# Kernel tuning notes

Measured on AMD Instinct MI355X. Metric: run time of the kernel, lower is better.

## Reference

```python
import math
import jax, jax.numpy as jnp
from jax import lax

D_MODEL = 1024
BATCH = 4
SEQ = 8192
DEPTH = 2

PLE_DIM = 256
N_EVEN = (DEPTH + 1) // 2
N_ODD = DEPTH // 2

DA_HEADS = 4
DA_HEAD_DIM = 64
DA_V_DIM = 2 * DA_HEAD_DIM
DA_QK_WIDTH = DA_HEADS * 2 * DA_HEAD_DIM
DA_WIDTH = DA_HEADS * DA_V_DIM

HG_HEADS = 4
HG_KDIM = 128
HG_VDIM = 128
HG_KWIDTH = HG_HEADS * HG_KDIM
HG_WIDTH = HG_HEADS * HG_VDIM
HG_CHUNK = 64

DL_HEADS = 16
DL_HEAD_DIM = D_MODEL // DL_HEADS
DL_PAIRS = ((128, 1), (512, 4), (2048, 16))

FFN_DIM = 4 * D_MODEL
ROPE_THETA = 500000.0
ROT_DIM = 64 // 4
ALPHA = (2 * DEPTH) ** 0.25
BETA = (8 * DEPTH) ** -0.25
LN_EPS = 1e-5
Q_BLOCK = 128


def layer_norm(x, g, b):
    xf = x.astype(jnp.float32)
    mu = jnp.mean(xf, -1, keepdims=True)
    var = jnp.mean(jnp.square(xf - mu), -1, keepdims=True)
    return ((xf - mu) * lax.rsqrt(var + LN_EPS) * g + b).astype(x.dtype)


def rms_norm(x, g):
    xf = x.astype(jnp.float32)
    return (xf * lax.rsqrt(jnp.mean(xf * xf, -1, keepdims=True) + LN_EPS) * g).astype(x.dtype)


def rope_tables(seq):
    inv = ROPE_THETA ** (-jnp.arange(0, ROT_DIM, 2, dtype=jnp.float32) / ROT_DIM)
    ang = jnp.arange(seq, dtype=jnp.float32)[:, None] * inv[None, :]
    return jnp.cos(ang), jnp.sin(ang)


def partial_rope(x, cos, sin):
    half = ROT_DIM // 2
    x1, x2, xp = x[..., :half], x[..., half:ROT_DIM], x[..., ROT_DIM:]
    c, s = cos.astype(x.dtype), sin.astype(x.dtype)
    return jnp.concatenate([x1 * c - x2 * s, x1 * s + x2 * c, xp], axis=-1)


def diff_attention(qa, ka, va, lam_params, sub_g, lam_init, cos, sin):
    B, S = qa.shape[:2]
    q = partial_rope(qa.transpose(0, 2, 3, 1, 4), cos, sin) * (DA_HEAD_DIM ** -0.5)
    k = partial_rope(ka.transpose(0, 2, 3, 1, 4), cos, sin)
    v = va.transpose(0, 2, 1, 3)
    lp = lam_params.astype(jnp.float32)
    lam = jnp.exp(jnp.sum(lp[0] * lp[1])) - jnp.exp(jnp.sum(lp[2] * lp[3])) + lam_init
    nb = S // Q_BLOCK
    qb = q.reshape(B, DA_HEADS, 2, nb, Q_BLOCK, DA_HEAD_DIM).transpose(3, 0, 1, 2, 4, 5)
    kpos = jnp.arange(S)

    def block(args):
        qi, i = args
        s = jnp.einsum('bhcqd,bhckd->bhcqk', qi, k).astype(jnp.float32)
        qpos = i * Q_BLOCK + jnp.arange(Q_BLOCK)
        s = jnp.where(kpos[None, :] <= qpos[:, None], s, -jnp.inf)
        pr = jax.nn.softmax(s, axis=-1)
        a = pr[:, :, 0] - lam * pr[:, :, 1]
        return jnp.einsum('bhqk,bhkd->bhqd', a.astype(v.dtype), v)

    o = lax.map(block, (qb, jnp.arange(nb)))
    o = o.transpose(1, 2, 0, 3, 4).reshape(B, DA_HEADS, S, DA_V_DIM)
    o = rms_norm(o, sub_g) * (1.0 - lam_init)
    return o.transpose(0, 2, 1, 3).reshape(B, S, DA_WIDTH)


def hgrn2(hq, hf, hi, hg, lb, out_g):
    B, S, H, dk = hq.shape
    dv = hi.shape[-1]
    f32 = jnp.float32
    q = jax.nn.silu(hq.astype(f32))
    f = lb + (1.0 - lb) * jax.nn.sigmoid(hf.astype(f32))
    kk = 1.0 - f
    logf = jnp.log(f)
    C = HG_CHUNK
    n = S // C

    def chunks(t):
        return t.reshape(B, n, C, H, t.shape[-1]).transpose(1, 0, 3, 2, 4)

    qc, kc, lc, vc = chunks(q), chunks(kk), chunks(logf), chunks(hi.astype(f32))
    b = jnp.cumsum(lc, axis=-2)
    b_last = b[..., C - 1:C, :]
    b_mid = b[..., C // 2 - 1:C // 2, :]
    a = jnp.einsum('nbhtk,nbhsk->nbhts', qc * jnp.exp(b - b_mid), kc * jnp.exp(b_mid - b))
    a = jnp.where(jnp.tril(jnp.ones((C, C), bool)), a, 0.0)
    o_intra = jnp.einsum('nbhts,nbhsv->nbhtv', a, vc)
    q_out = qc * jnp.exp(b)
    k_st = kc * jnp.exp(b_last - b)
    decay = jnp.exp(b_last[..., 0, :])

    def step(state, xs):
        qo, ks, vv, dc = xs
        o_inter = jnp.einsum('bhtk,bhkv->bhtv', qo, state)
        state = dc[..., None] * state + jnp.einsum('bhsk,bhsv->bhkv', ks, vv)
        return state, o_inter

    s0 = jnp.zeros((B, H, dk, dv), f32)
    _, o_inter = lax.scan(step, s0, (q_out, k_st, vc, decay))
    o = (o_intra + o_inter).transpose(1, 0, 3, 2, 4).reshape(B, S, H, dv)
    o = rms_norm(o, out_g) * jax.nn.silu(hg.astype(f32))
    return o.reshape(B, S, H * dv).astype(hi.dtype)


def even_mixer(x, w_in, w_out, lam_params, sub_g, lb, hg_g, lam_init, cos, sin):
    B, S, _ = x.shape
    h = x @ w_in
    sizes = (DA_QK_WIDTH, DA_QK_WIDTH, DA_WIDTH, HG_KWIDTH, HG_KWIDTH, HG_WIDTH, HG_WIDTH)
    cuts = [sum(sizes[:i + 1]) for i in range(len(sizes) - 1)]
    qa, ka, va, hq, hf, hi, hg = jnp.split(h, cuts, axis=-1)
    o_a = diff_attention(qa.reshape(B, S, DA_HEADS, 2, DA_HEAD_DIM),
                         ka.reshape(B, S, DA_HEADS, 2, DA_HEAD_DIM),
                         va.reshape(B, S, DA_HEADS, DA_V_DIM),
                         lam_params, sub_g, lam_init, cos, sin)
    o_b = hgrn2(hq.reshape(B, S, HG_HEADS, HG_KDIM), hf.reshape(B, S, HG_HEADS, HG_KDIM),
                hi.reshape(B, S, HG_HEADS, HG_VDIM), hg.reshape(B, S, HG_HEADS, HG_VDIM),
                lb.reshape(HG_HEADS, HG_KDIM), hg_g)
    return jnp.concatenate([o_a.astype(x.dtype), o_b.astype(x.dtype)], axis=-1) @ w_out


def dilated_branch(q, k, v, dil, span):
    B, H, S, hd = q.shape
    L = S // dil

    def to_res(t):
        return t.reshape(B, H, L, dil, hd).transpose(0, 1, 3, 2, 4)

    blk = span
    nb = -(-L // blk)
    pad = nb * blk - L

    def padl(t, front):
        return jnp.pad(t, ((0, 0), (0, 0), (0, 0), (front, pad), (0, 0)))

    qp = padl(to_res(q), 0).reshape(B, H, dil, nb, blk, hd)
    kp = padl(to_res(k), blk).reshape(B, H, dil, nb + 1, blk, hd)
    vp = padl(to_res(v), blk).reshape(B, H, dil, nb + 1, blk, hd)
    kw = jnp.concatenate([kp[:, :, :, :-1], kp[:, :, :, 1:]], axis=-2)
    vw = jnp.concatenate([vp[:, :, :, :-1], vp[:, :, :, 1:]], axis=-2)
    s = jnp.einsum('bhrnqd,bhrnkd->bhrnqk', qp, kw).astype(jnp.float32)
    a_idx = jnp.arange(blk)[:, None]
    c_idx = jnp.arange(2 * blk)[None, :]
    dist = blk + a_idx - c_idx
    key_idx = (jnp.arange(nb)[:, None, None] - 1) * blk + c_idx[None]
    valid = (dist >= 0)[None] & (dist <= span)[None] & (key_idx >= 0)
    s = jnp.where(valid, s, -jnp.inf)
    m = jnp.max(s, axis=-1, keepdims=True)
    e = jnp.exp(s - m)
    den = jnp.sum(e, axis=-1)
    o = jnp.einsum('bhrnqk,bhrnkd->bhrnqd', e.astype(v.dtype), vw) / den[..., None].astype(v.dtype)
    lse = m[..., 0] + jnp.log(den)
    o = o.reshape(B, H, dil, nb * blk, hd)[:, :, :, :L].transpose(0, 1, 3, 2, 4).reshape(B, H, S, hd)
    lse = lse.reshape(B, H, dil, nb * blk)[..., :L].transpose(0, 1, 3, 2).reshape(B, H, S)
    return o, lse


def odd_mixer(x, w_in, w_out, cos, sin):
    B, S, D = x.shape
    q, k, v = jnp.split(x @ w_in, 3, axis=-1)

    def heads(t):
        return t.reshape(B, S, DL_HEADS, DL_HEAD_DIM).transpose(0, 2, 1, 3)

    q = partial_rope(heads(q), cos, sin) * (DL_HEAD_DIM ** -0.5)
    k = partial_rope(heads(k), cos, sin)
    v = heads(v)
    outs, lses = [], []
    for (w, d) in DL_PAIRS:
        o, lse = dilated_branch(q, k, v, d, w // d)
        outs.append(o)
        lses.append(lse)
    wts = jax.nn.softmax(jnp.stack(lses, axis=0), axis=0)
    o = jnp.einsum('gbhs,gbhsd->bhsd', wts.astype(v.dtype), jnp.stack(outs, axis=0))
    return o.transpose(0, 2, 1, 3).reshape(B, S, D) @ w_out


def setup_inputs(seed: int = 0) -> dict:
    key = jax.random.key(seed)
    ks = jax.random.split(key, 20)
    f32 = jnp.float32

    def nrm(k, shape, s):
        return jax.random.normal(k, shape, f32) * s

    def gain(k, shape):
        return 1.0 + 0.02 * jax.random.normal(k, shape, f32)

    even_in = 2 * DA_QK_WIDTH + DA_WIDTH + 2 * HG_KWIDTH + 2 * HG_WIDTH
    return {
        "x": nrm(ks[0], (BATCH, SEQ, D_MODEL), 1.0),
        "p": nrm(ks[1], (DEPTH, BATCH, SEQ, PLE_DIM), 1.0),
        "ev_w_in": nrm(ks[2], (N_EVEN, D_MODEL, even_in), D_MODEL ** -0.5),
        "ev_w_out": nrm(ks[3], (N_EVEN, DA_WIDTH + HG_WIDTH, D_MODEL), BETA * (DA_WIDTH + HG_WIDTH) ** -0.5),
        "da_lambda": nrm(ks[4], (N_EVEN, 4, DA_HEAD_DIM), 0.1),
        "da_subln_g": gain(ks[5], (N_EVEN, DA_V_DIM)),
        "hg_lb_logits": nrm(ks[6], (N_EVEN + 1, HG_KWIDTH), 0.1),
        "hg_norm_g": gain(ks[7], (N_EVEN, HG_VDIM)),
        "od_w_in": nrm(ks[8], (N_ODD, D_MODEL, 3 * D_MODEL), D_MODEL ** -0.5),
        "od_w_out": nrm(ks[9], (N_ODD, D_MODEL, D_MODEL), BETA * D_MODEL ** -0.5),
        "ln1_g": gain(ks[10], (DEPTH, D_MODEL)),
        "ln1_b": nrm(ks[11], (DEPTH, D_MODEL), 0.02),
        "ffn_w1": nrm(ks[12], (DEPTH, D_MODEL, FFN_DIM), D_MODEL ** -0.5),
        "ffn_w2": nrm(ks[13], (DEPTH, FFN_DIM, D_MODEL), BETA * FFN_DIM ** -0.5),
        "ln2_g": gain(ks[14], (DEPTH, D_MODEL)),
        "ln2_b": nrm(ks[15], (DEPTH, D_MODEL), 0.02),
        "ple_w_proj": nrm(ks[16], (DEPTH, PLE_DIM, D_MODEL), PLE_DIM ** -0.5),
        "ple_w_gate": nrm(ks[17], (DEPTH, D_MODEL, D_MODEL), D_MODEL ** -0.5),
        "ple_norm_g": gain(ks[18], (DEPTH, D_MODEL)),
    }


def reference(x, p, ev_w_in, ev_w_out, da_lambda, da_subln_g, hg_lb_logits, hg_norm_g,
              od_w_in, od_w_out, ln1_g, ln1_b, ffn_w1, ffn_w2, ln2_g, ln2_b,
              ple_w_proj, ple_w_gate, ple_norm_g):
    S = x.shape[1]
    cos, sin = rope_tables(S)
    lb_all = jnp.cumsum(jax.nn.softmax(hg_lb_logits.astype(jnp.float32), axis=0), axis=0)
    for l in range(DEPTH):
        j = l // 2
        if l % 2 == 0:
            lam_init = 0.8 - 0.6 * math.exp(-0.3 * l)
            mix = even_mixer(x, ev_w_in[j], ev_w_out[j], da_lambda[j], da_subln_g[j],
                             lb_all[j], hg_norm_g[j], lam_init, cos, sin)
        else:
            mix = odd_mixer(x, od_w_in[j], od_w_out[j], cos, sin)
        x = layer_norm(ALPHA * x + mix, ln1_g[l], ln1_b[l])
        hdn = jnp.square(jax.nn.relu(x @ ffn_w1[l]))
        x = layer_norm(ALPHA * x + hdn @ ffn_w2[l], ln2_g[l], ln2_b[l])
        e = rms_norm(p[l] @ ple_w_proj[l], ple_norm_g[l])
        x = x + jax.nn.sigmoid(x @ ple_w_gate[l]) * e
    return x
```

## Files before the change

kernel.hip:

```cpp
#include <hip/hip_runtime.h>
#include <hip/hip_cooperative_groups.h>
#include <cstdio>
#include <cstdint>
namespace cg = cooperative_groups;
namespace pg8 {
#define PG8_LAS __attribute__((address_space(3)))
typedef unsigned short bf16_t;
typedef short bf16x8 __attribute__((ext_vector_type(8)));
typedef float f32x4 __attribute__((ext_vector_type(4)));
typedef unsigned u32x4 __attribute__((ext_vector_type(4)));
constexpr int BM = 256, BK = 64, HALF = 128, HTB = HALF * BK * 2  , STAGE_BYTES = 8 * HTB, NXCD = 8, WGM = 8;

__host__ __device__ __forceinline__ int lds_byte(int r, int c) { const int st = (r >> 4) * 2 + (c >> 5), rr = r & 15, cc = c & 31, ob = rr * 64 + cc * 2; return st * 1024 + (ob ^ (((ob >> 9) & 1) << 5)); }
__host__ __device__ __forceinline__ void stage_rc(int b, int& R, int& C) { const int st = b / 1024, sb = b % 1024, swz = sb ^ (((sb >> 9) & 1) << 5); R = (st >> 1) * 16 + swz / 64; C = (st & 1) * 32 + (swz % 64) / 2; }
__host__ __device__ __forceinline__ int perm32(int rho) { const int n = rho >> 4, i = rho & 15; return 8 * (i >> 2) + 4 * n + (i & 3); }

struct Unit { int pm, pn; };
struct Gemm { const bf16_t* A; const bf16_t* Bt; int M, N, K; };

struct StaticOrder {
    int nM, nN, nwg, G, c;
    __host__ __device__ void init(int M, int N, int G_, int c_) { nM = M / BM; nN = N / BM; nwg = nM * nN; G = G_; c = c_; }
    __host__ __device__ bool next(int i, Unit& u) const {
        const long L = (long)i * G + c; if (L >= nwg) return false;
// ... 547 lines not shown
constexpr size_t WS_BAR = 256 * 1024;
constexpr size_t WS_MISC = 512 * 1024;
constexpr size_t WS_CS = 1 * MiB;
constexpr size_t WS_WIN0 = 2 * MiB, WS_WOUT0 = 9 * MiB, WS_WIN1 = 11 * MiB, WS_WOUT1 = 17 * MiB, WS_W1 = 19 * MiB  , WS_W2 = 35 * MiB  , WS_WP = 51 * MiB  , WS_WG = 52 * MiB  ;
constexpr size_t WS_LSE = 56 * MiB;
constexpr size_t WS_XB = 64 * MiB, WS_MIX = 128 * MiB, WS_HB = 192 * MiB, WS_AUX = 448 * MiB, WS_END = 512 * MiB;
constexpr size_t WS_HGS = 416 * MiB, WS_HGD = 432 * MiB;
constexpr size_t WS_OB1 = 384 * MiB;
constexpr int LDS_BYTES = 147456;

__device__ __forceinline__ unsigned f2bf(float f) { unsigned u = __builtin_bit_cast(unsigned, f); return (u + 0x7fffu + ((u >> 16) & 1u)) >> 16; }
__device__ __forceinline__ unsigned pk2(float lo, float hi) { f32x2_t v = {lo, hi}; bf16x2_t b = __builtin_convertvector(v, bf16x2_t); return __builtin_bit_cast(unsigned, b); }
__device__ __forceinline__ float bf2f(unsigned v) { return __uint_as_float(v << 16); }
__device__ __forceinline__ float bflo(unsigned w) { return __uint_as_float(w << 16); }
__device__ __forceinline__ float bfhi(unsigned w) { return __uint_as_float(w & 0xffff0000u); }
__device__ __forceinline__ float shx(float v, int m, int lane) { return __builtin_bit_cast(float, __builtin_amdgcn_ds_bpermute((lane ^ m) << 2, __builtin_bit_cast(int, v))); }
__device__ __forceinline__ float wave_sum(float v, int lane) {
#pragma unroll
    for (int o = 1; o < 64; o <<= 1) v += shx(v, o, lane);
    return v;
}
__device__ __forceinline__ int crow(int reg, int h) { return (reg & 3) + 8 * (reg >> 2) + 4 * h; }
#define MFMA32(a, b, c) __builtin_amdgcn_mfma_f32_32x32x16_bf16((a), (b), (c), 0, 0, 0)
__device__ __forceinline__ bf16x8 pack8(const f32x16& x, int base) {
    v4u p; p.x = pk2(x[base], x[base + 1]); p.y = pk2(x[base + 2], x[base + 3]); p.z = pk2(x[base + 4], x[base + 5]); p.w = pk2(x[base + 6], x[base + 7]);
    return __builtin_bit_cast(bf16x8, p);
}
typedef short v4i16_t __attribute__((ext_vector_type(4)));
__device__ __forceinline__ s16x4 trrd(LAS unsigned char* p) { return __builtin_bit_cast(s16x4, __builtin_amdgcn_ds_read_tr16_b64_v4i16((LAS v4i16_t*)p)); }
__device__ __forceinline__ bf16x8 trfrag(LAS unsigned char* img, int pitch, int row_lo, int hi_delta, int col0, int lane) {
    const int i16 = lane & 15, q = i16 >> 2, p = i16 & 3, g16 = (lane >> 4) & 1;
    LAS unsigned char* a = img + (row_lo + q) * pitch + (col0 + 16 * g16 + 4 * p) * 2;
    const s16x4 lo = trrd(a), hi = trrd(a + hi_delta * pitch);
    return (bf16x8){lo[0], lo[1], lo[2], lo[3], hi[0], hi[1], hi[2], hi[3]};
}

struct Args {
    const float *x, *p, *ev_w_in, *ev_w_out, *da_lambda, *da_subln_g, *hg_lb_logits, *hg_norm_g, *od_w_in, *od_w_out, *ln1_g, *ln1_b, *ffn_w1, *ffn_w2, *ln2_g, *ln2_b, *ple_w_proj, *ple_w_gate, *ple_norm_g;
    float* out; unsigned char* ws;
};

__device__ __forceinline__ void p0_transpose_item(const float* W, int K, int N, u16* WT, LAS float* scr, int item, int lane, const float* gk = nullptr, const float* bk = nullptr, float* c1 = nullptr, float* c2 = nullptr) {
    const int nblk = N / 32, kb = item / nblk, nb = item % nblk, k0 = 64 * kb, n0 = 32 * nb;
#pragma unroll 8
    for (int i = 0; i < 32; ++i) { const int kk = 2 * i + (lane >> 5); scr[kk * 33 + (lane & 31)] = W[(size_t)(k0 + kk) * N + n0 + (lane & 31)]; }
    asm volatile("s_waitcnt lgkmcnt(0)" ::: "memory");
    const int c = lane & 7;
    float gs[8];
#pragma unroll
    for (int e = 0; e < 8; ++e) gs[e] = gk ? gk[k0 + 8 * c + e] : 1.f;
    if (gk) {
        const int n = lane & 31, kh = (lane >> 5) * 32; float s1 = 0.f, s2 = 0.f;
#pragma unroll 8
        for (int kk = 0; kk < 32; ++kk) { const float wv = scr[(kh + kk) * 33 + n]; s1 += gk[k0 + kh + kk] * wv; s2 += bk[k0 + kh + kk] * wv; }
        s1 += shx(s1, 32, lane); s2 += shx(s2, 32, lane);
        if (lane < 32) { atomicAdd(c1 + n0 + n, s1); atomicAdd(c2 + n0 + n, s2); }
    }
#pragma unroll
    for (int j = 0; j < 4; ++j) { const int n = (lane >> 3) + 8 * j; const LAS float* sp = scr + (8 * c) * 33 + n;
        v4u o; o.x = pk2(sp[0 * 33] * gs[0], sp[1 * 33] * gs[1]); o.y = pk2(sp[2 * 33] * gs[2], sp[3 * 33] * gs[3]); o.z = pk2(sp[4 * 33] * gs[4], sp[5 * 33] * gs[5]); o.w = pk2(sp[6 * 33] * gs[6], sp[7 * 33] * gs[7]);
        *(v4u*)(WT + (size_t)(n0 + n) * K + k0 + 8 * c) = o; }
    asm volatile("s_waitcnt lgkmcnt(0)" ::: "memory");
}
__device__ __forceinline__ void prologue(const Args& A, LAS unsigned char* lds, int gw, int NGW, int wave, int lane) {
    unsigned char* ws = A.ws;
    LAS float* scr = (LAS float*)(lds + wave * 16384);
    const int cnt[12] = {(1024 / 64) * (NIN0 / 32), 512, (1024 / 64) * (NIN1 / 32), 512, 2048, 2048, 2048, 2048, 128, 128, 512, 512};
    int total = 0;
#pragma unroll
    for (int i = 0; i < 12; ++i) total += cnt[i];
    for (int it = gw; it < total; it += NGW) {
        int r = it;
        if (r < cnt[0]) { p0_transpose_item(A.ev_w_in, 1024, NIN0, (u16*)(ws + WS_WIN0), scr, r, lane); continue; } r -= cnt[0];
        if (r < cnt[1]) { p0_transpose_item(A.ev_w_out, 1024, 1024, (u16*)(ws + WS_WOUT0), scr, r, lane); continue; } r -= cnt[1];
        if (r < cnt[2]) { p0_transpose_item(A.od_w_in, 1024, NIN1, (u16*)(ws + WS_WIN1), scr, r, lane); continue; } r -= cnt[2];
        if (r < cnt[3]) { p0_transpose_item(A.od_w_out, 1024, 1024, (u16*)(ws + WS_WOUT1), scr, r, lane); continue; } r -= cnt[3];
        if (r < 4096) { const int l = r >> 11; float* cv = (float*)(ws + WS_CVEC) + l * 10240; p0_transpose_item(A.ffn_w1 + (size_t)l * 1024 * 4096, 1024, 4096, (u16*)(ws + WS_W1 + l * 8 * MiB), scr, r & 2047, lane, A.ln1_g + l * 1024, A.ln1_b + l * 1024, cv, cv + 4096); continue; } r -= 4096;
        if (r < 4096) { const int l = r >> 11; p0_transpose_item(A.ffn_w2 + (size_t)l * 1024 * 4096, 4096, 1024, (u16*)(ws + WS_W2 + l * 8 * MiB), scr, r & 2047, lane); continue; } r -= 4096;
        if (r < 256) { const int l = r >> 7; p0_transpose_item(A.ple_w_proj + (size_t)l * 256 * 1024, 256, 1024, (u16*)(ws + WS_WP + l * (MiB / 2)), scr, r & 127, lane); continue; } r -= 256;
        { const int l = r >> 9; float* cv = (float*)(ws + WS_CVEC) + l * 10240 + 8192; p0_transpose_item(A.ple_w_gate + (size_t)l * 1024 * 1024, 1024, 1024, (u16*)(ws + WS_WG + l * 2 * MiB), scr, r & 511, lane, A.ln2_g + l * 1024, A.ln2_b + l * 1024, cv, cv + 1024); }
    }
    u16* XB = (u16*)(ws + WS_XB);
    for (int m = gw; m < MTOK; m += NGW) {
        const f32x4* xr = (const f32x4*)(A.x + (size_t)m * 1024) + lane; v2u* o = (v2u*)(XB + (size_t)m * 1024) + lane;
#pragma unroll
        for (int j = 0; j < 4; ++j) { const f32x4 v = xr[64 * j]; v2u w; w.x = pk2(v[0], v[1]); w.y = pk2(v[2], v[3]); o[64 * j] = w; }
    }
    { v4u* z = (v4u*)(ws + WS_STATS); for (int i = gw * 64 + lane; i < (int)((MiB + 256 * 1024) / 16); i += NGW * 64) z[i] = (v4u){0u, 0u, 0u, 0u}; }
    float* cs = (float*)(ws + WS_CS);
    for (int idx = gw * 64 + lane; idx < 65536; idx += NGW * 64) {
        const int pos = idx >> 3, e = idx & 7;
        double iv = 1.0;
#pragma unroll 1
        for (int k = 0; k < e; ++k) iv *= 0.19392274474868576;
        const float inv = (float)iv;
        const float angf = (float)pos * inv;
        double a = (double)angf; const double twopi = 6.283185307179586476925;
        const double kq = __builtin_rint(a / twopi); a -= kq * twopi;
        const double a2 = a * a; double sn = 0.0, cn = 0.0;
        double ts = a, tc = 1.0;
#pragma unroll 1
        for (int n = 0; n < 16; ++n) { cn += tc; sn += ts; tc *= -a2 / (double)((2 * n + 1) * (2 * n + 2)); ts *= -a2 / (double)((2 * n + 2) * (2 * n + 3)); }
        cs[idx] = (float)cn; cs[65536 + idx] = (float)sn;
    }
    float* misc = (float*)(ws + WS_MISC);
    for (int i = gw * 64 + lane; i < 512; i += NGW * 64) { const float l0 = A.hg_lb_logits[i], l1 = A.hg_lb_logits[512 + i]; misc[i] = 1.f / (1.f + __expf(l1 - l0)); }
}

__device__ __forceinline__ void ln_rows(float* X, u16* XBo, const float* g, const float* bta, float* rowss, const float* prow, u16* PBo, int gw, int NGW, int lane) {
    for (int m = gw; m < MTOK; m += NGW) {
        f32x4* xr = (f32x4*)(X + (size_t)m * 1024) + lane;
        f32x4 v[4]; float s = 0.f;
#pragma unroll
        for (int j = 0; j < 4; ++j) { v[j] = xr[64 * j]; s += (v[j][0] + v[j][1]) + (v[j][2] + v[j][3]); }
        const float mean = wave_sum(s, lane) * (1.f / 1024.f); float s2 = 0.f;
#pragma unroll
        for (int j = 0; j < 4; ++j) { v[j] = v[j] - mean; s2 += (v[j][0] * v[j][0] + v[j][1] * v[j][1]) + (v[j][2] * v[j][2] + v[j][3] * v[j][3]); }
        const float rstd = 1.f / sqrtf(wave_sum(s2, lane) * (1.f / 1024.f) + LN_EPS);
        v2u* o8 = (v2u*)(XBo + (size_t)m * 1024) + lane;
#pragma unroll
        for (int j = 0; j < 4; ++j) { const f32x4 gv = ((const f32x4*)g)[lane + 64 * j], bv = ((const f32x4*)bta)[lane + 64 * j];
            const f32x4 o = v[j] * rstd * gv + bv; xr[64 * j] = o; v2u w; w.x = pk2(o[0], o[1]); w.y = pk2(o[2], o[3]); o8[64 * j] = w; }
        if (rowss && lane == 0) rowss[m] = 0.f;
        if (prow) { const f32x4 pv = ((const f32x4*)(prow + (size_t)m * 256))[lane]; v2u w; w.x = pk2(pv[0], pv[1]); w.y = pk2(pv[2], pv[3]); ((v2u*)(PBo + (size_t)m * 256))[lane] = w; }
    }
}
__device__ __forceinline__ void p_rows(const float* prow, u16* PBo, int gw, int NGW, int lane) {
    for (int m = gw; m < MTOK; m += NGW) { const f32x4 pv = ((const f32x4*)(prow + (size_t)m * 256))[lane]; v2u w; w.x = pk2(pv[0], pv[1]); w.y = pk2(pv[2], pv[3]); ((v2u*)(PBo + (size_t)m * 256))[lane] = w; }
}
__device__ __forceinline__ void diff_combine_block(const u16* AUX, u16* MIX, const float* lam_p, const float* subg, size_t row0, int h, int tid) {
    const int lane = tid & 63;
    const float s01 = wave_sum(lam_p[lane] * lam_p[64 + lane], lane), s23 = wave_sum(lam_p[128 + lane] * lam_p[192 + lane], lane);
    const float lam = __expf(s01) - __expf(s23) + 0.2f;
    const int d0 = (tid & 15) * 8;
    float gv[8];
#pragma unroll
    for (int e = 0; e < 8; ++e) gv[e] = subg[d0 + e] * 0.8f;
#pragma unroll
    for (int it = 0; it < 8; ++it) {
        const size_t m = row0 + (tid >> 4) + 32 * it;
        const v4u a0 = *(const v4u*)(AUX + m * 1024 + h * 256 + d0), a1 = *(const v4u*)(AUX + m * 1024 + h * 256 + 128 + d0);
        float o[8];
        o[0] = bflo(a0.x) - lam * bflo(a1.x); o[1] = bfhi(a0.x) - lam * bfhi(a1.x); o[2] = bflo(a0.y) - lam * bflo(a1.y); o[3] = bfhi(a0.y) - lam * bfhi(a1.y);
        o[4] = bflo(a0.z) - lam * bflo(a1.z); o[5] = bfhi(a0.z) - lam * bfhi(a1.z); o[6] = bflo(a0.w) - lam * bflo(a1.w); o[7] = bfhi(a0.w) - lam * bfhi(a1.w);
        float ss = 0.f;
#pragma unroll
        for (int e = 0; e < 8; ++e) ss += o[e] * o[e];
        ss += shx(ss, 1, lane); ss += shx(ss, 2, lane); ss += shx(ss, 4, lane); ss += shx(ss, 8, lane);
        const float rs = __builtin_amdgcn_rsqf(ss * (1.f / 128.f) + LN_EPS);
        v4u w; w.x = pk2(o[0] * rs * gv[0], o[1] * rs * gv[1]); w.y = pk2(o[2] * rs * gv[2], o[3] * rs * gv[3]); w.z = pk2(o[4] * rs * gv[4], o[5] * rs * gv[5]); w.w = pk2(o[6] * rs * gv[6], o[7] * rs * gv[7]);
        *(v4u*)(MIX + m * 1024 + h * 128 + d0) = w;
    }
}
__device__ __forceinline__ void diff_combine(const u16* AUX, u16* MIX, const float* lam_p, const float* subg, int gw, int NGW, int lane) {
    const float s01 = wave_sum(lam_p[lane] * lam_p[64 + lane], lane), s23 = wave_sum(lam_p[128 + lane] * lam_p[192 + lane], lane);
    const float lam = __expf(s01) - __expf(s23) + 0.2f;
    const int h = lane >> 4, d0 = (lane & 15) * 8;
    float gv[8];
#pragma unroll
    for (int e = 0; e < 8; ++e) gv[e] = subg[d0 + e] * 0.8f;
    for (int m = gw; m < MTOK; m += NGW) {
        const v4u a0 = *(const v4u*)(AUX + (size_t)m * 1024 + h * 256 + d0), a1 = *(const v4u*)(AUX + (size_t)m * 1024 + h * 256 + 128 + d0);
        float o[8];
        o[0] = bflo(a0.x) - lam * bflo(a1.x); o[1] = bfhi(a0.x) - lam * bfhi(a1.x); o[2] = bflo(a0.y) - lam * bflo(a1.y); o[3] = bfhi(a0.y) - lam * bfhi(a1.y);
        o[4] = bflo(a0.z) - lam * bflo(a1.z); o[5] = bfhi(a0.z) - lam * bfhi(a1.z); o[6] = bflo(a0.w) - lam * bflo(a1.w); o[7] = bfhi(a0.w) - lam * bfhi(a1.w);
        float ss = 0.f;
#pragma unroll
        for (int e = 0; e < 8; ++e) ss += o[e] * o[e];
        ss += shx(ss, 1, lane); ss += shx(ss, 2, lane); ss += shx(ss, 4, lane); ss += shx(ss, 8, lane);
        const float rs = 1.f / sqrtf(ss * (1.f / 128.f) + LN_EPS);
        v4u w; w.x = pk2(o[0] * rs * gv[0], o[1] * rs * gv[1]); w.y = pk2(o[2] * rs * gv[2], o[3] * rs * gv[3]); w.z = pk2(o[4] * rs * gv[4], o[5] * rs * gv[5]); w.w = pk2(o[6] * rs * gv[6], o[7] * rs * gv[7]);
        *(v4u*)(MIX + (size_t)m * 1024 + h * 128 + d0) = w;
    }
}
namespace hg {
constexpr int P_QA = 272, P_QO = 264, P_TR = 320;
constexpr int O_QA = 0, O_KA = O_QA + 64 * P_QA, O_QO = O_KA + 64 * P_QA, O_KST = O_QO + 64 * P_QO, O_V = O_KST + 64 * P_TR, O_OST = O_V + 64 * P_TR, O_TOT = O_OST + 64 * 132 * 4, O_DEC = O_TOT + 2048, O_END = O_DEC + 512;
static_assert(O_END <= 131072, "hgrn lds");
template <bool OUT>
__device__ __forceinline__ void item(LAS unsigned char* L, const u16* __restrict__ H, int it, const float* __restrict__ lbv, float* Send, float* Drun, const float* __restrict__ outg, u16* MIX, const int tid, const float* Sst = nullptr) {
    const int  lane = tid & 63, w = __builtin_amdgcn_readfirstlane(tid >> 6), r = lane & 31, h = lane >> 5;
    const int tt = w & 1, vt = w >> 1;
    const int bh = it >> 4, run = it & 15, b = bh >> 2, hh = bh & 3;
    const int kd = tid & 127, seg = tid >> 7;
    const size_t row0 = (size_t)b * 8192 + (size_t)run * 512;
    const float lb = lbv[hh * 128 + kd];
    LAS float* TOT = (LAS float*)(L + O_TOT); LAS float* DEC = (LAS float*)(L + O_DEC); LAS float* OST = (LAS float*)(L + O_OST);
    f32x16 S[4];
#pragma unroll
    for (int k = 0; k < 4; ++k) S[k] = f32x16{};
    if (OUT && run > 0) {
        if (Sst) {
#pragma unroll
            for (int k = 0; k < 4; ++k)
#pragma unroll
                for (int i = 0; i < 16; ++i) S[k][i] = Sst[((((size_t)it * 4 + vt) * 4 + k) * 16 + i) * 64 + lane];
        } else {
            for (int rp = 0; rp < run; ++rp) { const int ip = bh * 16 + rp;
#pragma unroll
                for (int k = 0; k < 4; ++k)
#pragma unroll
                    for (int i = 0; i < 16; ++i) S[k][i] = Drun[ip * 128 + 32 * k + crow(i, h)] * S[k][i] + Send[((((size_t)ip * 4 + vt) * 4 + k) * 16 + i) * 64 + lane];
            }
        }
    }
    float bsum = 0.f;
    u16 nf[16], nq[16]; v4u nv[2]; v4u ng[2] = {{0u, 0u, 0u, 0u}, {0u, 0u, 0u, 0u}};
#define HG_ISSUE(rowc_) do { _Pragma("unroll") for (int i = 0; i < 16; ++i) { const u16* p = H + ((rowc_) + seg * 16 + i) * NIN0 + hh * 128 + kd; nf[i] = p[2048]; if (OUT) nq[i] = p[1536]; } \
        _Pragma("unroll") for (int n = 0; n < 2; ++n) { const int id = tid + 512 * n, t = id >> 4, c = id & 15; nv[n] = *(const v4u*)(H + ((rowc_) + t) * NIN0 + 2560 + hh * 128 + c * 8); } \
        if (OUT) { const u16* gp_ = H + ((rowc_) + (tid >> 3)) * NIN0 + 3072 + hh * 128 + (tid & 7) * 16; ng[0] = *(const v4u*)gp_; ng[1] = *(const v4u*)(gp_ + 8); } } while (0)
    HG_ISSUE(row0);
    for (int ch = 0; ch < 8; ++ch) {
// ... 189 lines not shown
        for (int ks = 0; ks < 4; ++ks) qf[ks] = qn[ks];
        __syncthreads();
        if (kr + 1 < nround) issue(QKV, DL_TASK(kr + 1), tid, pk, pv, qn);
        const int i0 = d.i0, g = d.g, sh = d.sh;
        const int qpos = d.res + ((i0 + 32 * w + r) << sh);
        f32x16 X[5];
#pragma unroll
        for (int kb = 0; kb < 5; ++kb) X[kb] = f32x16{};
        {
            LAS unsigned char* kbase = L + O_K + (32 * w + r) * KP + 8 * h * 2;
#pragma unroll
            for (int ks = 0; ks < 4; ++ks) {
                bf16x8 kf[5];
#pragma unroll
                for (int kb = 0; kb < 5; ++kb) kf[kb] = *(LAS bf16x8*)(kbase + 32 * kb * KP + 16 * ks * 2);
#pragma unroll
                for (int kb = 0; kb < 5; ++kb) X[kb] = MFMA32(kf[kb], qf[ks], X[kb]);
            }
        }
        float m = -INFINITY;
        const int kneg = 128 - i0 - 32 * w;
#pragma unroll
        for (int i = 0; i < 16; ++i) { const int c = crow(i, h);
            X[0][i] = (c >= r && c >= kneg) ? X[0][i] : -INFINITY; X[4][i] = (c <= r) ? X[4][i] : -INFINITY; }
        if (kneg > 32) {
#pragma unroll
            for (int kb = 1; kb < 4; ++kb)
#pragma unroll
                for (int i = 0; i < 16; ++i) X[kb][i] = (32 * kb + crow(i, h) >= kneg) ? X[kb][i] : -INFINITY;
        }
#pragma unroll
        for (int kb = 0; kb < 5; ++kb)
#pragma unroll
            for (int i = 0; i < 16; i += 2) m = fmaxf(m, fmaxf(X[kb][i], X[kb][i + 1]));
        m = fmaxf(m, shx(m, 32, lane));
        float l = 0.f;
#pragma unroll
        for (int kb = 0; kb < 5; ++kb)
#pragma unroll
            for (int i = 0; i < 16; ++i) { X[kb][i] = __builtin_amdgcn_exp2f(X[kb][i] - m); l += X[kb][i]; }
        l += shx(l, 32, lane);
        f32x16 y[2]; y[0] = f32x16{}; y[1] = f32x16{};
#pragma unroll
        for (int kb = 0; kb < 5; ++kb) {
            bf16x8 vf[2][2];
#pragma unroll
            for (int s2 = 0; s2 < 2; ++s2)
#pragma unroll
                for (int dt = 0; dt < 2; ++dt) vf[s2][dt] = trfrag(L + O_V, VP, 32 * w + 32 * kb + 16 * s2 + 4 * h, 8, 32 * dt, lane);
            const bf16x8 pb0 = pack8(X[kb], 0), pb1 = pack8(X[kb], 8);
            y[0] = MFMA32(vf[0][0], pb0, y[0]); y[1] = MFMA32(vf[0][1], pb0, y[1]); y[0] = MFMA32(vf[1][0], pb1, y[0]); y[1] = MFMA32(vf[1][1], pb1, y[1]);
        }
        const float inv = __builtin_amdgcn_rcpf(l);
        u16* ob = (g == 0 ? OBg0 : g == 1 ? OBg1 : OBg2) + (d.rowb + qpos) * 1024 + d.hd * 64;
#pragma unroll
        for (int dt = 0; dt < 2; ++dt)
#pragma unroll
            for (int gp = 0; gp < 2; ++gp) {
                const int ge = 2 * gp, go = 2 * gp + 1;
                unsigned e0 = pk2(y[dt][4 * ge] * inv, y[dt][4 * ge + 1] * inv), e1 = pk2(y[dt][4 * ge + 2] * inv, y[dt][4 * ge + 3] * inv);
                unsigned o0 = pk2(y[dt][4 * go] * inv, y[dt][4 * go + 1] * inv), o1 = pk2(y[dt][4 * go + 2] * inv, y[dt][4 * go + 3] * inv);
                const auto s0 = __builtin_amdgcn_permlane32_swap(e0, o0, false, false); const auto s1 = __builtin_amdgcn_permlane32_swap(e1, o1, false, false);
                const v4u wv = {s0[0], s1[0], s0[1], s1[1]};
                *(v4u*)(ob + 32 * dt + 8 * (2 * gp + h)) = wv; }
        if (h == 0) LSE[((size_t)g * MTOK + d.rowb + qpos) * 16 + d.hd] = (m + __log2f(l)) * 0.6931471805599453f;
        __syncthreads();
    }
}
}
__device__ __forceinline__ void dil_merge(const u16* OB0, const u16* OB1, const u16* OB2, const float* LSE, u16* MIX, int gw, int NGW, int lane) {
    const int hd = lane >> 2, dq = (lane & 3) * 16;
    for (int m = gw; m < MTOK; m += NGW) {
        const float l0 = LSE[((size_t)m) * 16 + hd], l1 = LSE[((size_t)MTOK + m) * 16 + hd], l2 = LSE[((size_t)2 * MTOK + m) * 16 + hd];
        const float mx = fmaxf(l0, fmaxf(l1, l2)); float w0 = __expf(l0 - mx), w1 = __expf(l1 - mx), w2 = __expf(l2 - mx); const float iz = 1.f / (w0 + w1 + w2); w0 *= iz; w1 *= iz; w2 *= iz;
        const size_t off = (size_t)m * 1024 + hd * 64 + dq;
#pragma unroll
        for (int j = 0; j < 2; ++j) { const v4u a = *(const v4u*)(OB0 + off + 8 * j), bq = *(const v4u*)(OB1 + off + 8 * j), c = *(const v4u*)(OB2 + off + 8 * j);
            const unsigned aw[4] = {a.x, a.y, a.z, a.w}, bw[4] = {bq.x, bq.y, bq.z, bq.w}, cw[4] = {c.x, c.y, c.z, c.w}; unsigned ow[4];
#pragma unroll
            for (int e = 0; e < 4; ++e) ow[e] = pk2(w0 * bflo(aw[e]) + w1 * bflo(bw[e]) + w2 * bflo(cw[e]), w0 * bfhi(aw[e]) + w1 * bfhi(bw[e]) + w2 * bfhi(cw[e]));
            *(v4u*)(MIX + off + 8 * j) = (v4u){ow[0], ow[1], ow[2], ow[3]}; }
    }
}
#ifndef ATT_ORDER
#define ATT_ORDER 2
#endif
#ifndef PROBE_A
#define PROBE_A MIX
#endif
#ifndef PROBE_B
#define PROBE_B WS_WOUT0
#endif
#ifndef PROBE_M
#define PROBE_M MTOK
#endif
#ifndef HEAVY_ALIGN
#define HEAVY_ALIGN true
#endif
#ifndef REP_PRO
#define REP_PRO 1
#endif
#ifndef REP_P1
#define REP_P1 1
#endif
#ifndef REP_HGA
#define REP_HGA 1
#endif
#ifndef REP_HGC
#define REP_HGC 1
#endif
#ifndef REP_CMB
#define REP_CMB 1
#endif
#ifndef REP_DIL
#define REP_DIL 1
#endif
#ifndef REP_MRG
#define REP_MRG 1
#endif
#ifndef REP_P6
#define REP_P6 1
#endif
#ifndef REP_ATT
#define REP_ATT 1
#endif
#ifndef PH_LO
#define PH_LO 0
#endif
#ifndef PH_HI
#define PH_HI 100
#endif
__device__ __forceinline__ int fresh_lane() { int l; asm volatile("v_mbcnt_lo_u32_b32 %0, -1, 0\n\tv_mbcnt_hi_u32_b32 %0, -1, %0" : "=v"(l)); return l; }
__device__ __forceinline__ unsigned xcc_id() { return (unsigned)__builtin_amdgcn_s_getreg((3 << 11) | 20) & 0xFu; }
__device__ __forceinline__ unsigned bar_ld(unsigned* p) { return __hip_atomic_load(p, __ATOMIC_RELAXED, __HIP_MEMORY_SCOPE_AGENT); }
__device__ __forceinline__ unsigned bar_add(unsigned* p) { return __hip_atomic_fetch_add(p, 1u, __ATOMIC_RELAXED, __HIP_MEMORY_SCOPE_AGENT); }
__device__ __forceinline__ void grid_bar(unsigned* bar, unsigned k, unsigned x, unsigned nloc, unsigned nx, int wave0) {
    asm volatile("s_waitcnt vmcnt(0) lgkmcnt(0)" ::: "memory");
    __syncthreads();
    if (wave0 == 0) {
        const int ln = fresh_lane();
        if (ln == 0) {
            const unsigned old = bar_add(&bar[1024 + 64 * x]);
            if (old + 1u == k * nloc) {
                __builtin_amdgcn_fence(__ATOMIC_RELEASE, "agent");
                asm volatile("s_waitcnt vmcnt(0)" ::: "memory");
                const unsigned og = bar_add(&bar[3072]);
                if (og + 1u == k * nx) bar_add(&bar[3136]);
                else while (bar_ld(&bar[3136]) < k) __builtin_amdgcn_s_sleep(1);
                __builtin_amdgcn_fence(__ATOMIC_ACQUIRE, "agent");
                bar_add(&bar[2048 + 64 * x]);
                asm volatile("s_waitcnt vmcnt(0)" ::: "memory");
            } else {
                while (bar_ld(&bar[2048 + 64 * x]) < k) __builtin_amdgcn_s_sleep(1);
                __builtin_amdgcn_fence(__ATOMIC_ACQUIRE, "agent");
                asm volatile("s_waitcnt vmcnt(0)" ::: "memory");
            }
        }
    }
    __syncthreads();
}
template <bool ALIGN = true, class Epi>
__device__ __forceinline__ void run_gemm(LAS unsigned char* lds, const u16* A, const u16* Bt, int N, int K, const Epi& E, int tid, int Mrows = MTOK) {
    asm volatile("" : "+v"(tid));
    pg8::Gemm g{A, Bt, Mrows, N, K}; int Gl = (int)gridDim.x, bxl = (int)blockIdx.x; asm volatile("" : "+s"(Gl), "+s"(bxl)); pg8::StaticOrder S; S.init(Mrows, N, Gl, bxl);
    pg8::gemm_phase<Epi, pg8::StaticOrder, ALIGN, PG8_SP2>(lds, g, S, E, tid);
}
__global__ void __launch_bounds__(512, 2) fwd_kernel(Args A) {
    extern __shared__ __attribute__((aligned(16))) unsigned char lds_raw[];
    LAS unsigned char* lds = (LAS unsigned char*)lds_raw;
    cg::grid_group grid = cg::this_grid();
    const int wave0 = __builtin_amdgcn_readfirstlane((int)threadIdx.x >> 6);
#define tid0 (wave0 * 64 + fresh_lane())
    const int G = gridDim.x, bx = blockIdx.x;
    const int vcu = (G % 8 == 0) ? (bx % 8) * (G / 8) + bx / 8 : bx;
    const int NGW = G * 8;
#define PHASE_IDS() int tid = tid0; asm volatile("" : "+v"(tid)); const int lane = tid & 63, wave = __builtin_amdgcn_readfirstlane(tid >> 6), gw = bx * 8 + wave; (void)lane; (void)gw;
    unsigned char* ws = A.ws;
    float* rowss0 = (float*)(ws + WS_ROWSS); float* stats0 = (float*)(ws + WS_STATS); const float* cvec0 = (const float*)(ws + WS_CVEC); const float* lbv = (const float*)(ws + WS_MISC); const float* cs = (const float*)(ws + WS_CS);
    u16* XB = (u16*)(ws + WS_XB); u16* MIX = (u16*)(ws + WS_MIX); u16* HB = (u16*)(ws + WS_HB); u16* AUX = (u16*)(ws + WS_AUX);
    float* HGS = (float*)(ws + WS_HGS); float* HGD = (float*)(ws + WS_HGD); float* LSE = (float*)(ws + WS_LSE); u16* OB1 = (u16*)(ws + WS_OB1);
    float* X = A.out;
    unsigned* barw = (unsigned*)(ws + WS_BAR); unsigned nbar = 0;
    const unsigned myx = xcc_id();
    if (threadIdx.x == 0) bar_add(&barw[64 * myx]);
    unsigned nloc = 1, nxc = 1;
#define GSYNC() do { ++nbar; grid_bar(barw, nbar, myx, nloc, nxc, wave0); } while (0)

    for (int rep_ = 0; rep_ < REP_PRO; ++rep_) { { PHASE_IDS(); prologue(A, lds, gw, NGW, wave, lane); } }
    grid.sync();
    { unsigned cnt = 0, mine = 0;
#pragma unroll
      for (unsigned jx = 0; jx < 16; ++jx) { const unsigned c = bar_ld(&barw[64 * jx]); cnt += (c > 0u) ? 1u : 0u; mine = (jx == myx) ? c : mine; }
      nloc = (unsigned)__builtin_amdgcn_readfirstlane((int)mine); nxc = (unsigned)__builtin_amdgcn_readfirstlane((int)cnt); }

    for (int l = 0; l < 2; ++l) {
        const u16* Ain = (l == 0) ? XB : (const u16*)X;
        if (l == 0) {
            for (int rep_ = 0; rep_ < REP_P1; ++rep_) { { pg8::EpiStore E{HB, NIN0, 0, 1024, 512, cs, nullptr, nullptr, nullptr}; run_gemm(lds, Ain, (const u16*)(ws + WS_WIN0), NIN0, 1024, E, tid0); } }
            GSYNC();
#ifndef NO_HGA
            for (int rep_ = 0; rep_ < REP_HGA; ++rep_) { for (int it = vcu; it < 256; it += G) { PHASE_IDS(); hg::item<false>(lds, HB, it, lbv, HGS, HGD, nullptr, nullptr, tid); } }
#endif
            GSYNC();
#ifndef NO_HGC
            for (int rep_ = 0; rep_ < REP_HGC; ++rep_) { for (int it = vcu; it < 256; it += G) { PHASE_IDS(); hg::item<true>(lds, HB, it, lbv, HGS, HGD, A.hg_norm_g, MIX, tid); } }
#endif
            __syncthreads();
            int Ga = G; asm volatile("" : "+s"(Ga));
#if ATT_ORDER == 2
            for (int rep_ = 0; rep_ < REP_ATT; ++rep_) {
                const int bhd = (Ga == 256) ? (vcu >> 4) : 0, jq = vcu & 15; const int b = bhd >> 2, hh = bhd & 3;
                if (Ga == 256) {
                    for (int sub = 0; sub < 4; ++sub)
                        for (int grp = 0; grp < 2; ++grp) {
                            int tidA = tid0; asm volatile("" : "+v"(tidA));
                            const int c = sub >> 1, half = sub & 1, vh = hh * 4 + sub, qb = grp ? jq : 31 - jq;
                            attn_body::attn_unit<8>(b, (2 * hh + c) * 64, 512 + (2 * hh + c) * 64, 1024 + hh * 128 + half * 64, vh * 64, qb,
                                                    (const attn_body::bf16*)HB, (const attn_body::bf16*)HB, (const attn_body::bf16*)HB, (attn_body::bf16*)AUX, (char*)lds_raw, tidA);
                        }
                    asm volatile("s_waitcnt vmcnt(0)" ::: "memory");
                    __syncthreads();
                    for (int grp = 0; grp < 2; ++grp) { PHASE_IDS(); diff_combine_block(AUX, MIX, A.da_lambda, A.da_subln_g, (size_t)b * 8192 + (size_t)(grp ? jq : 31 - jq) * 256, hh, tid); }
                }
            }
            if (Ga != 256)
#endif
            for (int rep_ = 0; rep_ < REP_ATT; ++rep_)
            for (int gi = vcu; gi < 512; gi += Ga) {
                int bhd, qb;
#if ATT_ORDER == 1
                if (Ga == 256) { const int j = vcu & 31; if (gi < 256) { bhd = 2 * (vcu >> 5); qb = 31 - j; } else { bhd = 2 * (vcu >> 5) + 1; qb = j; } }
#else
                if (Ga == 256) { bhd = vcu >> 4; const int j = vcu & 15; qb = (gi < 256) ? 31 - j : j; }
#endif
                else { bhd = gi >> 5; qb = 31 - (gi & 31); }
                const int b = bhd >> 2, hh = bhd & 3;
                for (int sub = 0; sub < 4; ++sub) {
                    int tidA = tid0; asm volatile("" : "+v"(tidA));
                    const int c = sub >> 1, half = sub & 1, vh = hh * 4 + sub;
#ifndef NO_ATTN
                    attn_body::attn_unit<8>(b, (2 * hh + c) * 64, 512 + (2 * hh + c) * 64, 1024 + hh * 128 + half * 64, vh * 64, qb,
                                            (const attn_body::bf16*)HB, (const attn_body::bf16*)HB, (const attn_body::bf16*)HB, (attn_body::bf16*)AUX, (char*)lds_raw, tidA);
#endif
                }
                asm volatile("s_waitcnt vmcnt(0)" ::: "memory");
                __syncthreads();
                { PHASE_IDS(); diff_combine_block(AUX, MIX, A.da_lambda, A.da_subln_g, (size_t)b * 8192 + (size_t)qb * 256, hh, tid); }
            }
            GSYNC();
        } else {
            { pg8::EpiStore E{HB, NIN1, 0, 2048, 1024, cs, nullptr, nullptr, nullptr}; run_gemm(lds, Ain, (const u16*)(ws + WS_WIN1), NIN1, 1024, E, tid0); }
            GSYNC();
#ifndef NO_DIL
            for (int rep_ = 0; rep_ < REP_DIL; ++rep_) { { PHASE_IDS(); dl::phase(lds, HB, AUX, OB1, XB, LSE, vcu, G, tid); } }
#endif
            GSYNC();
            for (int rep_ = 0; rep_ < REP_MRG; ++rep_) { { PHASE_IDS(); dil_merge(AUX, OB1, XB, LSE, MIX, gw, NGW, lane); } }
            GSYNC();
        }
        float* rowss = rowss0 + (size_t)l * MTOK; float* st1 = stats0 + (size_t)(2 * l) * MTOK * 2; float* st2 = stats0 + (size_t)(2 * l + 1) * MTOK * 2; const float* cv = cvec0 + l * 10240;
        { PHASE_IDS(); p_rows(A.p + (size_t)l * MTOK * PLE, AUX, gw, NGW, lane); }
        { pg8::EpiResid E{Ain, XB, nullptr, nullptr, nullptr, st1}; run_gemm<HEAVY_ALIGN>(lds, MIX, (const u16*)(ws + (l == 0 ? WS_WOUT0 : WS_WOUT1)), 1024, 1024, E, tid0); }
#ifdef PROBE_OUTP
        for (int q_ = 0; q_ < PROBE_OUTP; ++q_) { pg8::EpiStore E{HB + (size_t)64 * MiB, 1024, 0, 0, 0, cs, nullptr, nullptr, nullptr}; run_gemm(lds, PROBE_A, (const u16*)(ws + PROBE_B), 1024, 1024, E, tid0, PROBE_M); }
#endif
#ifdef PROBE_RESID
        { pg8::EpiResid E{XB, HB + (size_t)64 * MiB, st1, A.ln1_g, A.ln1_b, PROBE_RESID == 2 ? (float*)nullptr : (float*)(HB + (size_t)96 * MiB)}; run_gemm(lds, MIX, (const u16*)(ws + WS_WOUT0), 1024, 1024, E, tid0); }
#endif
        GSYNC();
        for (int rep_ = 0; rep_ < REP_P6; ++rep_) { pg8::EpiStore E{HB, FFD, 1, 0, 0, cs, st1, cv, cv + 4096}; run_gemm(lds, XB, (const u16*)(ws + WS_W1 + l * 8 * MiB), FFD, 1024, E, tid0); }
        { pg8::EpiE E{MIX, rowss}; run_gemm(lds, AUX, (const u16*)(ws + WS_WP + l * (MiB / 2)), 1024, PLE, E, tid0); }
        GSYNC();
#ifdef PROBE_EGEMM
        for (int q_ = 0; q_ < PROBE_EGEMM; ++q_) { pg8::EpiE E{AUX, (float*)(ws + WS_LSE)}; run_gemm(lds, AUX, (const u16*)(ws + WS_WP + l * (MiB / 2)), 1024, PLE, E, tid0); }
#endif
#ifdef PROBE_FFN2
        { pg8::EpiStore E{AUX, 1024, 0, 0, 0, cs, nullptr, nullptr, nullptr}; run_gemm(lds, HB, (const u16*)(ws + WS_W2 + l * 8 * MiB), 1024, FFD, E, tid0); }
#endif
        { pg8::EpiResid E{XB, XB, st1, A.ln1_g + l * 1024, A.ln1_b + l * 1024, st2}; run_gemm<HEAVY_ALIGN>(lds, HB, (const u16*)(ws + WS_W2 + l * 8 * MiB), 1024, FFD, E, tid0); }
        GSYNC();
        { pg8::EpiGate E{l == 0 ? (float*)nullptr : X, XB, st2, A.ln2_g + l * 1024, A.ln2_b + l * 1024, cv + 8192, cv + 9216, MIX, rowss, A.ple_norm_g + l * 1024, l == 0 ? (u16*)X : (u16*)nullptr}; run_gemm<HEAVY_ALIGN>(lds, XB, (const u16*)(ws + WS_WG + l * 2 * MiB), 1024, 1024, E, tid0); }
        if (l == 0) GSYNC();
    }
#ifdef PROBE_BARS
    for (int i = 0; i < PROBE_BARS; ++i) GSYNC();
#endif
}

extern "C" void kernel_launch(void* const* d_in, const int* in_sizes, int n_in, void* d_out, int out_size, void* d_ws, size_t ws_size, hipStream_t stream) {
    static int grid = 0;
    if (grid == 0) {
        if (n_in != 19 || out_size != MTOK * DMODEL || ws_size < WS_END) { fprintf(stderr, "kernel_launch: unexpected shapes (n_in %d, out %d, ws %zu)\n", n_in, out_size, ws_size); grid = -1; return; }
        int dev = 0, cus = 0, per_cu = 0;
        if (hipGetDevice(&dev) != hipSuccess || hipDeviceGetAttribute(&cus, hipDeviceAttributeMultiprocessorCount, dev) != hipSuccess) { grid = -1; return; }
        if (hipFuncSetAttribute((const void*)fwd_kernel, hipFuncAttributeMaxDynamicSharedMemorySize, LDS_BYTES) != hipSuccess) { fprintf(stderr, "kernel_launch: hipFuncSetAttribute failed\n"); grid = -1; return; }
        if (hipOccupancyMaxActiveBlocksPerMultiprocessor(&per_cu, (const void*)fwd_kernel, 512, LDS_BYTES) != hipSuccess || per_cu < 1) { fprintf(stderr, "kernel_launch: occupancy query says %d\n", per_cu); per_cu = 1; }
        (void)hipGetLastError();
        grid = cus * per_cu;
    }
    if (grid < 0) return;
    if (hipMemsetAsync((char*)d_ws, 0, WS_BAR + 16384, stream) != hipSuccess) { fprintf(stderr, "kernel_launch: memset failed\n"); return; }
    Args a{};
    const float** f = (const float**)&a;
    for (int i = 0; i < 19; ++i) f[i] = (const float*)d_in[i];
    a.out = (float*)d_out; a.ws = (unsigned char*)d_ws;
    void* args[] = {&a};
    hipError_t e = hipLaunchCooperativeKernel((const void*)fwd_kernel, dim3(grid), dim3(512), args, LDS_BYTES, stream);
    if (e != hipSuccess) fprintf(stderr, "cooperative launch failed: %s (grid %d)\n", hipGetErrorString(e), grid);
}
```

Baseline: 3.045 ms.

## Hoist per-layer embedding bf16 conversion into prologue and widen conversion stores

Converts both layers' per-layer embedding inputs p to bf16 once in the prologue, writing them into spare space in the output buffer, and drops the per-layer p_rows pass that ran before the output projection. The x-to-bf16 conversion now loads two f32x4 per lane and writes 16-byte stores instead of 8-byte ones. The FFN1 GEMM gets an explicit LIGHT_ALIGN template argument, and probe-only pair scheduling and SP2 knobs are added. The p staging relies on scratch space past 64 MiB in the output buffer, which must not be overwritten before both layers have read it.

```diff
diff --git a/kernel.hip b/kernel.hip
--- a/kernel.hip
+++ b/kernel.hip
@@ -653,9 +653,9 @@
     }
     u16* XB = (u16*)(ws + WS_XB);
     for (int m = gw; m < MTOK; m += NGW) {
-        const f32x4* xr = (const f32x4*)(A.x + (size_t)m * 1024) + lane; v2u* o = (v2u*)(XB + (size_t)m * 1024) + lane;
-#pragma unroll
-        for (int j = 0; j < 4; ++j) { const f32x4 v = xr[64 * j]; v2u w; w.x = pk2(v[0], v[1]); w.y = pk2(v[2], v[3]); o[64 * j] = w; }
+        const f32x4* xr = (const f32x4*)(A.x + (size_t)m * 1024) + 2 * lane; v4u* o = (v4u*)(XB + (size_t)m * 1024) + lane;
+#pragma unroll
+        for (int j = 0; j < 2; ++j) { const f32x4 v = xr[128 * j], v2 = xr[128 * j + 1]; v4u w; w.x = pk2(v[0], v[1]); w.y = pk2(v[2], v[3]); w.z = pk2(v2[0], v2[1]); w.w = pk2(v2[2], v2[3]); o[64 * j] = w; }
     }
     { v4u* z = (v4u*)(ws + WS_STATS); for (int i = gw * 64 + lane; i < (int)((MiB + 256 * 1024) / 16); i += NGW * 64) z[i] = (v4u){0u, 0u, 0u, 0u}; }
     float* cs = (float*)(ws + WS_CS);
@@ -699,6 +699,12 @@
 __device__ __forceinline__ void p_rows(const float* prow, u16* PBo, int gw, int NGW, int lane) {
     for (int m = gw; m < MTOK; m += NGW) { const f32x4 pv = ((const f32x4*)(prow + (size_t)m * 256))[lane]; v2u w; w.x = pk2(pv[0], pv[1]); w.y = pk2(pv[2], pv[3]); ((v2u*)(PBo + (size_t)m * 256))[lane] = w; }
 }
+__device__ __forceinline__ void p_rows2(const float* prow, u16* PBo, int gw, int NGW, int lane) {
+    for (int m = gw; m < 2 * MTOK; m += NGW) {
+        if (lane < 32) { const f32x4 a = ((const f32x4*)(prow + (size_t)m * 256))[2 * lane], b = ((const f32x4*)(prow + (size_t)m * 256))[2 * lane + 1];
+            v4u w; w.x = pk2(a[0], a[1]); w.y = pk2(a[2], a[3]); w.z = pk2(b[0], b[1]); w.w = pk2(b[2], b[3]); ((v4u*)(PBo + (size_t)m * 256))[lane] = w; }
+    }
+}
 __device__ __forceinline__ void diff_combine_block(const u16* AUX, u16* MIX, const float* lam_p, const float* subg, size_t row0, int h, int tid) {
     const int lane = tid & 63;
     const float s01 = wave_sum(lam_p[lane] * lam_p[64 + lane], lane), s23 = wave_sum(lam_p[128 + lane] * lam_p[192 + lane], lane);
@@ -1054,6 +1060,15 @@
             *(v4u*)(MIX + off + 8 * j) = (v4u){ow[0], ow[1], ow[2], ow[3]}; }
     }
 }
+#ifndef PROBE_SP2
+#define PROBE_SP2 true
+#endif
+#ifndef LIGHT_ALIGN
+#define LIGHT_ALIGN true
+#endif
+#ifndef PROBE_PAIR
+#define PROBE_PAIR 0
+#endif
 #ifndef ATT_ORDER
 #define ATT_ORDER 2
 #endif
@@ -1131,11 +1146,24 @@
     }
     __syncthreads();
 }
+struct PairOrder {
+    int v;
+    __device__ __forceinline__ bool next(int i, pg8::Unit& u) const { if (i >= 2) return false; u.pm = v >> 1; u.pn = 2 * (v & 1) + i; return true; }
+    __device__ __forceinline__ void a_ready(const pg8::Unit&) const {}
+    __device__ __forceinline__ void done(const pg8::Unit&) const {}
+};
 template <bool ALIGN = true, class Epi>
+__device__ __forceinline__ void run_gemm_pair(LAS unsigned char* lds, const u16* A, const u16* Bt, int K, const Epi& E, int tid, int vcu) {
+    asm volatile("" : "+v"(tid));
+    int vl = vcu; asm volatile("" : "+s"(vl));
+    pg8::Gemm g{A, Bt, MTOK, 1024, K}; PairOrder S{vl};
+    pg8::gemm_phase<Epi, PairOrder, ALIGN, PG8_SP2>(lds, g, S, E, tid);
+}
+template <bool ALIGN = true, bool SP2 = true, class Epi>
 __device__ __forceinline__ void run_gemm(LAS unsigned char* lds, const u16* A, const u16* Bt, int N, int K, const Epi& E, int tid, int Mrows = MTOK) {
     asm volatile("" : "+v"(tid));
     pg8::Gemm g{A, Bt, Mrows, N, K}; int Gl = (int)gridDim.x, bxl = (int)blockIdx.x; asm volatile("" : "+s"(Gl), "+s"(bxl)); pg8::StaticOrder S; S.init(Mrows, N, Gl, bxl);
-    pg8::gemm_phase<Epi, pg8::StaticOrder, ALIGN, PG8_SP2>(lds, g, S, E, tid);
+    pg8::gemm_phase<Epi, pg8::StaticOrder, ALIGN, SP2>(lds, g, S, E, tid);
 }
 __global__ void __launch_bounds__(512, 2) fwd_kernel(Args A) {
     extern __shared__ __attribute__((aligned(16))) unsigned char lds_raw[];
@@ -1152,13 +1180,14 @@
     u16* XB = (u16*)(ws + WS_XB); u16* MIX = (u16*)(ws + WS_MIX); u16* HB = (u16*)(ws + WS_HB); u16* AUX = (u16*)(ws + WS_AUX);
     float* HGS = (float*)(ws + WS_HGS); float* HGD = (float*)(ws + WS_HGD); float* LSE = (float*)(ws + WS_LSE); u16* OB1 = (u16*)(ws + WS_OB1);
     float* X = A.out;
+    u16* PBall = (u16*)((unsigned char*)A.out + 64 * MiB);
     unsigned* barw = (unsigned*)(ws + WS_BAR); unsigned nbar = 0;
     const unsigned myx = xcc_id();
     if (threadIdx.x == 0) bar_add(&barw[64 * myx]);
     unsigned nloc = 1, nxc = 1;
 #define GSYNC() do { ++nbar; grid_bar(barw, nbar, myx, nloc, nxc, wave0); } while (0)
 
-    for (int rep_ = 0; rep_ < REP_PRO; ++rep_) { { PHASE_IDS(); prologue(A, lds, gw, NGW, wave, lane); } }
+    for (int rep_ = 0; rep_ < REP_PRO; ++rep_) { { PHASE_IDS(); prologue(A, lds, gw, NGW, wave, lane); p_rows2(A.p, PBall, gw, NGW, lane); } }
     grid.sync();
     { unsigned cnt = 0, mine = 0;
 #pragma unroll
@@ -1231,17 +1260,16 @@
             GSYNC();
         }
         float* rowss = rowss0 + (size_t)l * MTOK; float* st1 = stats0 + (size_t)(2 * l) * MTOK * 2; float* st2 = stats0 + (size_t)(2 * l + 1) * MTOK * 2; const float* cv = cvec0 + l * 10240;
-        { PHASE_IDS(); p_rows(A.p + (size_t)l * MTOK * PLE, AUX, gw, NGW, lane); }
         { pg8::EpiResid E{Ain, XB, nullptr, nullptr, nullptr, st1}; run_gemm<HEAVY_ALIGN>(lds, MIX, (const u16*)(ws + (l == 0 ? WS_WOUT0 : WS_WOUT1)), 1024, 1024, E, tid0); }
 #ifdef PROBE_OUTP
-        for (int q_ = 0; q_ < PROBE_OUTP; ++q_) { pg8::EpiStore E{HB + (size_t)64 * MiB, 1024, 0, 0, 0, cs, nullptr, nullptr, nullptr}; run_gemm(lds, PROBE_A, (const u16*)(ws + PROBE_B), 1024, 1024, E, tid0, PROBE_M); }
+        for (int q_ = 0; q_ < PROBE_OUTP; ++q_) { pg8::EpiStore E{HB + (size_t)64 * MiB, 1024, 0, 0, 0, cs, nullptr, nullptr, nullptr}; if (PROBE_PAIR && G == 256) run_gemm_pair(lds, PROBE_A, (const u16*)(ws + PROBE_B), 1024, E, tid0, vcu); else run_gemm<true, PROBE_SP2>(lds, PROBE_A, (const u16*)(ws + PROBE_B), 1024, 1024, E, tid0, PROBE_M); }
 #endif
 #ifdef PROBE_RESID
         { pg8::EpiResid E{XB, HB + (size_t)64 * MiB, st1, A.ln1_g, A.ln1_b, PROBE_RESID == 2 ? (float*)nullptr : (float*)(HB + (size_t)96 * MiB)}; run_gemm(lds, MIX, (const u16*)(ws + WS_WOUT0), 1024, 1024, E, tid0); }
 #endif
         GSYNC();
-        for (int rep_ = 0; rep_ < REP_P6; ++rep_) { pg8::EpiStore E{HB, FFD, 1, 0, 0, cs, st1, cv, cv + 4096}; run_gemm(lds, XB, (const u16*)(ws + WS_W1 + l * 8 * MiB), FFD, 1024, E, tid0); }
-        { pg8::EpiE E{MIX, rowss}; run_gemm(lds, AUX, (const u16*)(ws + WS_WP + l * (MiB / 2)), 1024, PLE, E, tid0); }
+        for (int rep_ = 0; rep_ < REP_P6; ++rep_) { pg8::EpiStore E{HB, FFD, 1, 0, 0, cs, st1, cv, cv + 4096}; run_gemm<LIGHT_ALIGN>(lds, XB, (const u16*)(ws + WS_W1 + l * 8 * MiB), FFD, 1024, E, tid0); }
+        { pg8::EpiE E{MIX, rowss}; run_gemm(lds, PBall + (size_t)l * MTOK * PLE, (const u16*)(ws + WS_WP + l * (MiB / 2)), 1024, PLE, E, tid0); }
         GSYNC();
 #ifdef PROBE_EGEMM
         for (int q_ = 0; q_ < PROBE_EGEMM; ++q_) { pg8::EpiE E{AUX, (float*)(ws + WS_LSE)}; run_gemm(lds, AUX, (const u16*)(ws + WS_WP + l * (MiB / 2)), 1024, PLE, E, tid0); }
```

After: 3.025 ms. No clear change (-0.7%).
